# Optimization experiments

Hardware: AMD Instinct MI355X
Metric: run time of the kernel (lower is better)

Reference implementation:

```python
import math
import jax, jax.numpy as jnp
from jax import lax
import numpy as np

D_MODEL = 2048
BATCH = 2
SEQ = 8192
DEPTH = 4

MIX_WIDTH = D_MODEL
N_MIXERS = 4
GROUP_WIDTH = MIX_WIDTH // N_MIXERS
HEAD_DIM = 128
N_HEADS = GROUP_WIDTH // HEAD_DIM
LRU_BLOCKS = 8
LRU_BLOCK_DIM = GROUP_WIDTH // LRU_BLOCKS
LRU_C = 8.0
SHORT_CONV = 4
FFN_CONV = 3
D_FF = ((8 * D_MODEL // 3 + 255) // 256) * 256
FOX_BLOCK = 128
GDN_CHUNK = 64
DILATED_PAIRS = ((128, 1), (512, 4), (2048, 16))
EPS = 1e-6
NEG_INF = -1e30

IN_SIZES = (GROUP_WIDTH, GROUP_WIDTH,
            3 * GROUP_WIDTH, N_HEADS,
            3 * GROUP_WIDTH, GROUP_WIDTH, N_HEADS, N_HEADS,
            3 * GROUP_WIDTH)
IN_COLS = sum(IN_SIZES)


def rmsnorm(x, gain):
    xf = x.astype(jnp.float32)
    y = xf * lax.rsqrt(jnp.mean(xf * xf, axis=-1, keepdims=True) + EPS)
    return (y * gain).astype(x.dtype)


def group_rmsnorm(y, gain, group):
    B, T, W = y.shape
    yg = y.astype(jnp.float32).reshape(B, T, W // group, group)
    yg = yg * lax.rsqrt(jnp.mean(yg * yg, axis=-1, keepdims=True) + EPS)
    return yg.reshape(B, T, W) * gain


def causal_dwconv(x, w, b=None):
    K = w.shape[0]
    T = x.shape[1]
    xp = jnp.pad(x, ((0, 0), (K - 1, 0), (0, 0)))
    y = sum(xp[:, k:k + T, :] * w[k] for k in range(K))
    return y if b is None else y + b


def split_cols(z, sizes):
    idx = np.cumsum(sizes)[:-1].tolist()
    return jnp.split(z, idx, axis=-1)


def to_heads(z):
    B, T, W = z.shape
    return z.reshape(B, T, W // HEAD_DIM, HEAD_DIM).transpose(0, 2, 1, 3)


def from_heads(z):
    B, H, T, d = z.shape
    return z.transpose(0, 2, 1, 3).reshape(B, T, H * d)


def l2norm(t):
    return t * lax.rsqrt(jnp.sum(t * t, axis=-1, keepdims=True) + EPS)


def rg_lru(xa, conv_w, conv_b, wa, ba, wx, bx, lam):
    B, T, W = xa.shape
    xc = causal_dwconv(xa, conv_w, conv_b).astype(jnp.float32)
    xb = xc.reshape(B, T, LRU_BLOCKS, LRU_BLOCK_DIM)
    r = jax.nn.sigmoid(jnp.einsum('btnc,ncd->btnd', xb, wa).reshape(B, T, W) + ba)
    i = jax.nn.sigmoid(jnp.einsum('btnc,ncd->btnd', xb, wx).reshape(B, T, W) + bx)
    log_a = -LRU_C * r * jax.nn.softplus(-lam)
    a = jnp.exp(log_a)
    u = jnp.sqrt(-jnp.expm1(2.0 * log_a)) * (i * xc)

    def combine(left, right):
        a_l, h_l = left
        a_r, h_r = right
        return a_l * a_r, a_r * h_l + h_r

    _, h = lax.associative_scan(combine, (a, u), axis=1)
    return h


def forgetting_attention(q, k, v, log_f):
    B, H, T, hd = q.shape
    nb = T // FOX_BLOCK
    c = jnp.cumsum(log_f, axis=-1)
    q = q * hd ** -0.5
    qb = jnp.moveaxis(q.reshape(B, H, nb, FOX_BLOCK, hd), 2, 0)
    cb = jnp.moveaxis(c.reshape(B, H, nb, FOX_BLOCK), 2, 0)
    starts = jnp.arange(nb) * FOX_BLOCK
    kpos = jnp.arange(T)

    def block(args):
        q_blk, c_blk, start = args
        s = jnp.einsum('bhqd,bhkd->bhqk', q_blk, k).astype(jnp.float32)
        s = s + c_blk[..., :, None] - c[..., None, :]
        qpos = start + jnp.arange(FOX_BLOCK)
        s = jnp.where(kpos[None, :] <= qpos[:, None], s, NEG_INF)
        p = jax.nn.softmax(s, axis=-1)
        return jnp.einsum('bhqk,bhkd->bhqd', p.astype(v.dtype), v)

    o = lax.map(block, (qb, cb, starts))
    return jnp.moveaxis(o, 0, 2).reshape(B, H, T, hd)


def gated_delta_rule(q, k, v, g, beta):
    B, H, T, dk = q.shape
    dv = v.shape[-1]
    C = GDN_CHUNK
    N = T // C
    q = q * dk ** -0.5
    qc = q.reshape(B, H, N, C, dk)
    kc = k.reshape(B, H, N, C, dk)
    vc = v.reshape(B, H, N, C, dv)
    bc = beta.reshape(B, H, N, C)
    gc = jnp.cumsum(g.reshape(B, H, N, C), axis=-1)
    tril = jnp.tril(jnp.ones((C, C), bool))
    strict = jnp.tril(jnp.ones((C, C), bool), -1)
    diff = gc[..., :, None] - gc[..., None, :]
    decay = jnp.where(tril, jnp.exp(jnp.where(tril, diff, 0.0)), 0.0)
    kbeta = kc * bc[..., None]
    vbeta = vc * bc[..., None]
    kk = jnp.einsum('bhnid,bhnjd->bhnij', kbeta, kc) * decay
    a_mat = jnp.where(strict, kk, 0.0) + jnp.eye(C, dtype=jnp.float32)
    rhs = jnp.concatenate([vbeta, kbeta * jnp.exp(gc)[..., None]], axis=-1)
    sol = lax.linalg.triangular_solve(a_mat, rhs, left_side=True, lower=True, unit_diagonal=True)
    u, w = sol[..., :dv], sol[..., dv:]
    qk = jnp.where(tril, jnp.einsum('bhnid,bhnjd->bhnij', qc, kc) * decay, 0.0)
    xs = tuple(jnp.moveaxis(t, 2, 0) for t in (qc, kc, u, w, qk, gc))

    def step(S, inp):
        q_i, k_i, u_i, w_i, qk_i, g_i = inp
        v_new = u_i - jnp.einsum('bhcd,bhde->bhce', w_i, S)
        o_inter = jnp.einsum('bhcd,bhde->bhce', q_i * jnp.exp(g_i)[..., None], S)
        o = o_inter + jnp.einsum('bhij,bhje->bhie', qk_i, v_new)
        g_last = g_i[..., -1:]
        S = S * jnp.exp(g_last)[..., None] + jnp.einsum(
            'bhcd,bhce->bhde', k_i * jnp.exp(g_last - g_i)[..., None], v_new)
        return S, o

    S0 = jnp.zeros((B, H, dk, dv), jnp.float32)
    _, o = lax.scan(step, S0, xs)
    return jnp.moveaxis(o, 0, 2).reshape(B, H, T, dv)


def gated_deltanet(qkv, z, beta_logit, alpha_logit, conv_w, a_log, dt_bias, norm_g):
    qkv = jax.nn.silu(causal_dwconv(qkv, conv_w)).astype(jnp.float32)
    q, k, v = [to_heads(t) for t in jnp.split(qkv, 3, axis=-1)]
    q, k = l2norm(q), l2norm(k)
    beta = jax.nn.sigmoid(beta_logit.astype(jnp.float32)).transpose(0, 2, 1)
    g = (-jnp.exp(a_log) * jax.nn.softplus(alpha_logit.astype(jnp.float32) + dt_bias)).transpose(0, 2, 1)
    o = gated_delta_rule(q, k, v, g, beta)
    o = o * lax.rsqrt(jnp.mean(o * o, axis=-1, keepdims=True) + EPS) * norm_g
    o = o * jax.nn.silu(to_heads(z).astype(jnp.float32))
    return from_heads(o)


def window_attention_lse(q, k, v, span):
    *lead, L, hd = q.shape
    nl = len(lead)
    n = -(-L // span)
    padw = [(0, 0)] * nl + [(0, n * span - L), (0, 0)]

    def blocks(t):
        return jnp.pad(t, padw).reshape(*lead, n, span, hd)

    def with_prev(t):
        prev = jnp.pad(t, [(0, 0)] * nl + [(1, 0), (0, 0), (0, 0)])[..., :-1, :, :]
        return jnp.concatenate([prev, t], axis=-2)

    qb = blocks(q * hd ** -0.5)
    kk = with_prev(blocks(k))
    vv = with_prev(blocks(v))
    s = jnp.einsum('...nqd,...nkd->...nqk', qb, kk).astype(jnp.float32)
    i = jnp.arange(span)[:, None]
    j = jnp.arange(2 * span)[None, :]
    dist = i + span - j
    key_pos = jnp.arange(n)[:, None, None] * span - span + j
    mask = (dist >= 0) & (dist <= span) & (key_pos >= 0)
    s = jnp.where(mask, s, NEG_INF)
    m = jnp.max(s, axis=-1, keepdims=True)
    p = jnp.exp(s - m)
    den = jnp.sum(p, axis=-1, keepdims=True)
    out = jnp.einsum('...nqk,...nkd->...nqd', p.astype(v.dtype), vv) / den.astype(v.dtype)
    lse = (m + jnp.log(den))[..., 0]
    out = out.reshape(*lead, n * span, hd)[..., :L, :]
    lse = lse.reshape(*lead, n * span)[..., :L]
    return out, lse


def dilated_branch(q, k, v, window, dil):
    B, H, T, hd = q.shape
    Td = T // dil

    def to_res(t):
        return t.reshape(B, H, Td, dil, hd).swapaxes(2, 3)

    o, lse = window_attention_lse(to_res(q), to_res(k), to_res(v), window // dil)
    return o.swapaxes(2, 3).reshape(B, H, T, hd), lse.swapaxes(2, 3).reshape(B, H, T)


def dilated_attention(q, k, v):
    outs, lses = [], []
    for window, dil in DILATED_PAIRS:
        o, lse = dilated_branch(q, k, v, window, dil)
        outs.append(o)
        lses.append(lse)
    wts = jax.nn.softmax(jnp.stack(lses), axis=0)
    return jnp.einsum('gbht,gbhtd->bhtd', wts.astype(q.dtype), jnp.stack(outs))


def conv_ffn(h, w_up, conv_w, conv_b, w_down):
    u = causal_dwconv(h @ w_up, conv_w, conv_b)
    up, gate = jnp.split(u, 2, axis=-1)
    return (jax.nn.silu(gate) * up) @ w_down


def setup_inputs(seed: int = 0) -> dict:
    key = jax.random.key(seed)
    ks = iter(jax.random.split(key, 32))
    f32 = jnp.float32

    def nrm(shape, scale):
        return scale * jax.random.normal(next(ks), shape, f32)

    def gain(shape):
        return 1.0 + 0.02 * jax.random.normal(next(ks), shape, f32)

    res_scale = (2 * DEPTH) ** -0.5
    x = jax.random.normal(next(ks), (BATCH, SEQ, D_MODEL), f32)
    norm_mix = gain((DEPTH, D_MODEL))
    w_in = nrm((DEPTH, D_MODEL, IN_COLS), D_MODEL ** -0.5)
    lru_conv_w = nrm((DEPTH, SHORT_CONV, GROUP_WIDTH), SHORT_CONV ** -0.5)
    lru_conv_b = nrm((DEPTH, GROUP_WIDTH), 0.01)
    lru_wa = nrm((DEPTH, LRU_BLOCKS, LRU_BLOCK_DIM, LRU_BLOCK_DIM), LRU_BLOCK_DIM ** -0.5)
    lru_ba = nrm((DEPTH, GROUP_WIDTH), 0.01)
    lru_wx = nrm((DEPTH, LRU_BLOCKS, LRU_BLOCK_DIM, LRU_BLOCK_DIM), LRU_BLOCK_DIM ** -0.5)
    lru_bx = nrm((DEPTH, GROUP_WIDTH), 0.01)
    a_c = jax.random.uniform(next(ks), (DEPTH, GROUP_WIDTH), f32, 0.9, 0.999)
    a_base = a_c ** (1.0 / LRU_C)
    lru_lambda = jnp.log(a_base) - jnp.log1p(-a_base)
    fox_f_bias = 3.0 + nrm((DEPTH, N_HEADS), 0.5)
    gdn_conv_w = nrm((DEPTH, SHORT_CONV, 3 * GROUP_WIDTH), SHORT_CONV ** -0.5)
    gdn_a_log = jnp.log(jax.random.uniform(next(ks), (DEPTH, N_HEADS), f32, 1.0, 16.0))
    dt = jnp.exp(jax.random.uniform(next(ks), (DEPTH, N_HEADS), f32, math.log(1e-3), math.log(1e-1)))
    gdn_dt_bias = dt + jnp.log(-jnp.expm1(-dt))
    gdn_norm = gain((DEPTH, HEAD_DIM))
    norm_a = gain((DEPTH, GROUP_WIDTH))
    norm_b = gain((DEPTH, GROUP_WIDTH))
    norm_d = gain((DEPTH, GROUP_WIDTH))
    w_out = nrm((DEPTH, MIX_WIDTH, D_MODEL), MIX_WIDTH ** -0.5 * res_scale)
    norm_ffn = gain((DEPTH, D_MODEL))
    ffn_w_up = nrm((DEPTH, D_MODEL, 2 * D_FF), D_MODEL ** -0.5)
    ffn_conv_w = nrm((DEPTH, FFN_CONV, 2 * D_FF), FFN_CONV ** -0.5)
    ffn_conv_b = nrm((DEPTH, 2 * D_FF), 0.01)
    ffn_w_down = nrm((DEPTH, D_FF, D_MODEL), D_FF ** -0.5 * res_scale)
    norm_final = gain((D_MODEL,))
    return {"x": x, "norm_mix": norm_mix, "w_in": w_in,
            "lru_conv_w": lru_conv_w, "lru_conv_b": lru_conv_b,
            "lru_wa": lru_wa, "lru_ba": lru_ba, "lru_wx": lru_wx, "lru_bx": lru_bx,
            "lru_lambda": lru_lambda, "fox_f_bias": fox_f_bias,
            "gdn_conv_w": gdn_conv_w, "gdn_a_log": gdn_a_log, "gdn_dt_bias": gdn_dt_bias,
            "gdn_norm": gdn_norm, "norm_a": norm_a, "norm_b": norm_b, "norm_d": norm_d,
            "w_out": w_out, "norm_ffn": norm_ffn, "ffn_w_up": ffn_w_up,
            "ffn_conv_w": ffn_conv_w, "ffn_conv_b": ffn_conv_b, "ffn_w_down": ffn_w_down,
            "norm_final": norm_final}

# ... rest of the reference not shown
```

## Files before the change

### kernel.hip

```cpp
#include <hip/hip_runtime.h>
#include <hip/hip_cooperative_groups.h>
#include <cstdio>
#include <cstdint>
namespace cg = cooperative_groups;
namespace pg8 {
#define PG8_LAS __attribute__((address_space(3)))
typedef unsigned short bf16_t;
typedef short bf16x8 __attribute__((ext_vector_type(8)));
typedef float f32x4 __attribute__((ext_vector_type(4)));
typedef unsigned u32x4 __attribute__((ext_vector_type(4)));
constexpr int BM = 256, BK = 64, HALF = 128, HTB = HALF * BK * 2  , STAGE_BYTES = 8 * HTB, NXCD = 8, WGM = 8;

__host__ __device__ __forceinline__ int lds_byte(int r, int c) { const int st = (r >> 4) * 2 + (c >> 5), rr = r & 15, cc = c & 31, ob = rr * 64 + cc * 2; return st * 1024 + (ob ^ (((ob >> 9) & 1) << 5)); }
__host__ __device__ __forceinline__ void stage_rc(int b, int& R, int& C) { const int st = b / 1024, sb = b % 1024, swz = sb ^ (((sb >> 9) & 1) << 5); R = (st >> 1) * 16 + swz / 64; C = (st & 1) * 32 + (swz % 64) / 2; }
__host__ __device__ __forceinline__ int perm32(int rho) { const int n = rho >> 4, i = rho & 15; return 8 * (i >> 2) + 4 * n + (i & 3); }

struct Unit { int pm, pn; };
struct Gemm { const bf16_t* A; const bf16_t* Bt; int M, N, K; };

struct StaticOrder {
    int nM, nN, nwg, G, c;
    __host__ __device__ void init(int M, int N, int G_, int c_) { nM = M / BM; nN = N / BM; nwg = nM * nN; G = G_; c = c_; }
    __host__ __device__ bool next(int i, Unit& u) const {
        const long L = (long)i * G + c; if (L >= nwg) return false;
// ... 535 lines not shown
            const float bl = GL[(m0 + tid) * 16 + 4 + hh], al = GL[(m0 + tid) * 16 + 8 + hh];
            const float g = -__expf(P.in(12)[l * 4 + hh]) * softplusf_(al + P.in(13)[l * 4 + hh]);
            float sc = g;
#pragma unroll
            for (int o = 1; o < 64; o <<= 1) { const float nn = __shfl_up(sc, o); if (lane >= o) sc += nn; }
            gcs[tid] = sc; eg[tid] = __expf(sc); bet[tid] = sigmoidf_(bl);
        }
    }
    __syncthreads();
    {
        const int row = tid >> 2, j = tid & 3; LAS float* base = (row < 64) ? (Qf + row * 132) : (Kf + (row - 64) * 132);
        float ss = 0.f;
#pragma unroll 8
        for (int e = 0; e < 32; ++e) { const float x = base[4 * e + j]; ss += x * x; }
        ss += __shfl_xor(ss, 1); ss += __shfl_xor(ss, 2);
        const float rn = rsqrtf(ss + EPS) * ((row < 64) ? 0.08838834764831845f : 1.0f);
#pragma unroll 8
        for (int e = 0; e < 32; ++e) base[4 * e + j] *= rn;
    }
    __syncthreads();
    {
        const int ti = tid >> 3, tj = tid & 7;
        float akk[8], aqk[8];
#pragma unroll
        for (int jj = 0; jj < 8; ++jj) { akk[jj] = 0.f; aqk[jj] = 0.f; }
        for (int d = 0; d < 128; d += 4) {
            const f32x4 ki = *(const LAS f32x4*)(Kf + ti * 132 + d), qi = *(const LAS f32x4*)(Qf + ti * 132 + d);
#pragma unroll
            for (int jj = 0; jj < 8; ++jj) {
                const f32x4 kj = *(const LAS f32x4*)(Kf + (8 * jj + tj) * 132 + d);
                akk[jj] += (ki.x * kj.x + ki.y * kj.y) + (ki.z * kj.z + ki.w * kj.w);
                aqk[jj] += (qi.x * kj.x + qi.y * kj.y) + (qi.z * kj.z + qi.w * kj.w);
            }
        }
        const float gi = gcs[ti], bi = bet[ti];
#pragma unroll
        for (int jj = 0; jj < 8; ++jj) {
            const int j = 8 * jj + tj;
            const float dec = (j <= ti) ? __expf(gi - gcs[j]) : 0.f;
            KK[ti * 68 + j] = (j < ti) ? akk[jj] * bi * dec : 0.f;
            QKm[ti * 68 + j] = (j <= ti) ? aqk[jj] * dec : 0.f;
        }
    }
    __syncthreads();
    unsigned char* rec = P.ws() + WS_GREC + (size_t)unit * GREC_BYTES;
    {
#pragma unroll
        for (int it = 0; it < 2; ++it) {
            const int chunk = tid + it * NTHR, c = chunk >> 4, p0 = (chunk & 15) * 8; const float e = eg[c]; float v[8];
#pragma unroll
            for (int j = 0; j < 8; ++j) v[j] = Qf[c * 132 + (p0 & ~31) + perm32((p0 & 31) + j)] * e;
            u32x4 o; o.x = pk2(v[0], v[1]); o.y = pk2(v[2], v[3]); o.z = pk2(v[4], v[5]); o.w = pk2(v[6], v[7]);
            *(u32x4*)(rec + 16384 + (size_t)(c * 128 + p0) * 2) = o;
        }
        {
            const int i = tid >> 3, p0 = (tid & 7) * 8; float v[8];
#pragma unroll
            for (int j = 0; j < 8; ++j) v[j] = QKm[i * 68 + (p0 & ~31) + perm32((p0 & 31) + j)];
            u32x4 o; o.x = pk2(v[0], v[1]); o.y = pk2(v[2], v[3]); o.z = pk2(v[4], v[5]); o.w = pk2(v[6], v[7]);
            *(u32x4*)(rec + 32768 + (size_t)(i * 64 + p0) * 2) = o;
        }
        const float glast = gcs[63];
#pragma unroll
        for (int it = 0; it < 2; ++it) {
            const int chunk = tid + it * NTHR, dk = chunk & 127, p0 = (chunk >> 7) * 8; float v[8];
#pragma unroll
            for (int j = 0; j < 8; ++j) { const int c = (p0 & ~31) + perm32((p0 & 31) + j); v[j] = Kf[c * 132 + dk] * __expf(glast - gcs[c]); }
            u32x4 o; o.x = pk2(v[0], v[1]); o.y = pk2(v[2], v[3]); o.z = pk2(v[4], v[5]); o.w = pk2(v[6], v[7]);
            *(u32x4*)(rec + 40960 + (size_t)(dk * 64 + p0) * 2) = o;
        }
        if (tid == 0) ((float*)(P.ws() + WS_GLAST))[unit] = __expf(glast);
    }
    if (tid < 256) {
        const int col = tid; float sol[64];
        if (col < 128) {
#pragma unroll
            for (int j = 0; j < 64; ++j) sol[j] = Vf[j * 132 + col] * bet[j];
        } else {
#pragma unroll
            for (int j = 0; j < 64; ++j) sol[j] = Kf[j * 132 + (col - 128)] * bet[j] * eg[j];
        }
#pragma unroll
        for (int i = 1; i < 64; ++i) {
            float acc = sol[i];
#pragma unroll
            for (int j4 = 0; j4 < (i + 3) / 4; ++j4) {
                const f32x4 kk = *(const LAS f32x4*)(KK + i * 68 + 4 * j4);
                acc -= kk.x * sol[4 * j4 + 0]; acc -= kk.y * sol[4 * j4 + 1]; acc -= kk.z * sol[4 * j4 + 2]; acc -= kk.w * sol[4 * j4 + 3];
            }
            sol[i] = acc;
        }
        if (col < 128) {
            float* U = (float*)(P.ws() + WS_GU) + (size_t)unit * 8192;
#pragma unroll
            for (int i = 0; i < 64; ++i) U[i * 128 + col] = sol[i];
        } else {
            const int dk = col - 128; const int pos = (dk & ~31) + invperm32(dk & 31);
            bf16_t* Wp = (bf16_t*)rec;
#pragma unroll
            for (int i = 0; i < 64; ++i) Wp[i * 128 + pos] = (bf16_t)f2bf(-sol[i]);
        }
    }
    __syncthreads();
}

constexpr int AT_KSTR = 272, AT_VSTR = 320;
constexpr int AT_KBUF = 64 * AT_KSTR, AT_VBUF = 64 * AT_VSTR;
constexpr int AT_K0 = 0, AT_V0 = 2 * AT_KBUF, AT_C0 = AT_V0 + 2 * AT_VBUF;

__device__ __forceinline__ s16x4 vtr(const LAS unsigned char* p) {
    typedef short v4i16_t __attribute__((ext_vector_type(4)));
    return __builtin_bit_cast(s16x4, __builtin_amdgcn_ds_read_tr16_b64_v4i16((LAS v4i16_t*)p));
}

template <int MODE>
__device__ __forceinline__ void attn_unit(const Ctx& P, int l, LAS unsigned char* lds, int tid, int wave, int lane,
                                          int b, int hh, int dil, int res, int m0, int branch) {
    const bf16_t* Z = (const bf16_t*)(P.ws() + WS_Z);
    const int qcol = (MODE == 0 ? ZC_BQ : ZC_DQ) + hh * 128, kcol = (MODE == 0 ? ZC_BK : ZC_DK) + hh * 128, vcol = (MODE == 0 ? ZC_BV : ZC_DV) + hh * 128;
    const size_t rowbase = (size_t)b * T + res;
    const float* FC = (const float*)(P.ws() + WS_FOXC) + (size_t)(b * 4 + hh) * T;
    const int ql = lane & 31, hi = lane >> 5;
    const int mq_lo = m0 + 32 * wave, mq = mq_lo + ql, mq_hi = mq_lo + 31;
    const int kt_lo = (MODE == 0) ? 0 : ((m0 >= 128 ? m0 - 128 : 0) >> 6), kt_hi = (m0 >> 6) + 3;
    constexpr float SC2 = 0.08838834764831845f * 1.4426950408889634f, L2E = 1.4426950408889634f;

    bf16x8 qf[8];
    {
        const bf16_t* qp = Z + (rowbase + (size_t)mq * dil) * NZ + qcol + 8 * hi;
#pragma unroll
        for (int ks = 0; ks < 8; ++ks) qf[ks] = *(const bf16x8*)(qp + 16 * ks);
    }
    float cq2 = 0.f;
    if (MODE == 0) cq2 = FC[mq] * L2E;

    const int srow = tid >> 3, spart = tid & 7;
    u32x4 kr0, kr1, vr0, vr1; float cr = 0.f;
    auto gload = [&](int kt) {
        const int mk = 64 * kt + srow;
        const bf16_t* rp = Z + (rowbase + (size_t)mk * dil) * NZ;
        kr0 = *(const u32x4*)(rp + kcol + spart * 16); kr1 = *(const u32x4*)(rp + kcol + spart * 16 + 8);
        vr0 = *(const u32x4*)(rp + vcol + spart * 16); vr1 = *(const u32x4*)(rp + vcol + spart * 16 + 8);
        if (MODE == 0 && tid < 64) cr = FC[64 * kt + tid] * L2E;
    };
    auto lstore = [&](int buf) {
        LAS unsigned char* kb = lds + AT_K0 + buf * AT_KBUF + srow * AT_KSTR + spart * 32;
        *(LAS u32x4*)kb = kr0; *(LAS u32x4*)(kb + 16) = kr1;
        LAS unsigned char* vb = lds + AT_V0 + buf * AT_VBUF + srow * AT_VSTR + spart * 32;
        *(LAS u32x4*)vb = vr0; *(LAS u32x4*)(vb + 16) = vr1;
        if (MODE == 0 && tid < 64) ((LAS float*)(lds + AT_C0))[buf * 64 + tid] = cr;
    };

    f32x16 O[4];
#pragma unroll
    for (int mt = 0; mt < 4; ++mt)
#pragma unroll
        for (int r = 0; r < 16; ++r) O[mt][r] = 0.f;
    float m_run = -INFINITY, l_run = 0.f;

    __syncthreads();
    gload(kt_lo); lstore(0);
    __syncthreads();

    const int gq = lane >> 4, li = lane & 15, tq = li >> 2, tp = li & 3;
    const int vbase_lane = (4 * (gq >> 1) + tq) * AT_VSTR + (16 * (gq & 1) + 4 * tp) * 2;

    for (int kt = kt_lo; kt <= kt_hi; ++kt) {
        const int buf = (kt - kt_lo) & 1;
        if (kt < kt_hi) gload(kt + 1);
        const bool need = (MODE == 0) ? (64 * kt <= mq_hi) : ((64 * kt + 63 >= mq_lo - 128) && (64 * kt <= mq_hi));
        if (need) {
            const LAS unsigned char* kb = lds + AT_K0 + buf * AT_KBUF + ql * AT_KSTR + hi * 16;
            f32x16 p0, p1;
// ... 39 lines not shown
                }
            }
            mx = fmaxf(mx, __shfl_xor(mx, 32));
            const float m_new = fmaxf(m_run, mx);
            const float m_use = (m_new == -INFINITY) ? 0.f : m_new;
            const float alpha = __builtin_amdgcn_exp2f(m_run - m_use);
            float ls = 0.f;
#pragma unroll
            for (int r = 0; r < 16; ++r) { p0[r] = __builtin_amdgcn_exp2f(p0[r] - m_use); p1[r] = __builtin_amdgcn_exp2f(p1[r] - m_use); ls += p0[r] + p1[r]; }
            const float m_run_prev = m_run;
            l_run = l_run * alpha + ls; m_run = m_new;
            if (!__all(m_new == m_run_prev)) {
#pragma unroll
            for (int mt = 0; mt < 4; ++mt)
#pragma unroll
                for (int r = 0; r < 16; ++r) O[mt][r] *= alpha;
            }
            bf16x8 pf[4];
#pragma unroll
            for (int s = 0; s < 4; ++s) {
                u32x4 w;
                if (s < 2) { w.x = pk2(p0[8 * s + 0], p0[8 * s + 1]); w.y = pk2(p0[8 * s + 2], p0[8 * s + 3]); w.z = pk2(p0[8 * s + 4], p0[8 * s + 5]); w.w = pk2(p0[8 * s + 6], p0[8 * s + 7]); }
                else { const int s2 = s - 2; w.x = pk2(p1[8 * s2 + 0], p1[8 * s2 + 1]); w.y = pk2(p1[8 * s2 + 2], p1[8 * s2 + 3]); w.z = pk2(p1[8 * s2 + 4], p1[8 * s2 + 5]); w.w = pk2(p1[8 * s2 + 6], p1[8 * s2 + 7]); }
                pf[s] = __builtin_bit_cast(bf16x8, w);
            }
            const LAS unsigned char* vb = lds + AT_V0 + buf * AT_VBUF + vbase_lane;
#pragma unroll
            for (int mt = 0; mt < 4; ++mt)
#pragma unroll
                for (int s = 0; s < 4; ++s) {
                    const s16x4 lo = vtr(vb + (16 * s) * AT_VSTR + mt * 64);
                    const s16x4 hi4 = vtr(vb + (16 * s + 8) * AT_VSTR + mt * 64);
                    const bf16x8 vf = {lo[0], lo[1], lo[2], lo[3], hi4[0], hi4[1], hi4[2], hi4[3]};
                    O[mt] = __builtin_amdgcn_mfma_f32_32x32x16_bf16(vf, pf[s], O[mt], 0, 0, 0);
                }
        }
        if (kt < kt_hi) lstore(buf ^ 1);
        __syncthreads();
    }
    const float l_tot = l_run + __shfl_xor(l_run, 32);
    const float inv = 1.0f / l_tot;
    const size_t orow = rowbase + (size_t)mq * dil;
    if (MODE == 0) {
        float ss = 0.f;
#pragma unroll
        for (int mt = 0; mt < 4; ++mt)
#pragma unroll
            for (int r = 0; r < 16; ++r) { O[mt][r] *= inv; ss += O[mt][r] * O[mt][r]; }
        ss += __shfl_xor(ss, 32);
        const float rn = rsqrtf(ss * (1.0f / 128.0f) + EPS);
        const float* nb = P.in(16) + l * 512 + hh * 128;
        bf16_t* yp = (bf16_t*)(P.ws() + WS_Y) + orow * DM + 512 + hh * 128;
#pragma unroll
        for (int mt = 0; mt < 4; ++mt)
#pragma unroll
            for (int a = 0; a < 4; ++a) {
                const int dv = 32 * mt + 8 * a + 4 * hi; const f32x4 g = *(const f32x4*)(nb + dv);
                u32x2 w; w.x = pk2(O[mt][4 * a + 0] * rn * g.x, O[mt][4 * a + 1] * rn * g.y); w.y = pk2(O[mt][4 * a + 2] * rn * g.z, O[mt][4 * a + 3] * rn * g.w);
                *(u32x2*)(yp + dv) = w;
            }
    } else {
        bf16_t* op = (bf16_t*)(P.ws() + WS_OD) + ((size_t)branch * M + orow) * 512 + hh * 128;
#pragma unroll
        for (int mt = 0; mt < 4; ++mt)
#pragma unroll
            for (int a = 0; a < 4; ++a) {
                const int dv = 32 * mt + 8 * a + 4 * hi;
                u32x2 w; w.x = pk2(O[mt][4 * a + 0] * inv, O[mt][4 * a + 1] * inv); w.y = pk2(O[mt][4 * a + 2] * inv, O[mt][4 * a + 3] * inv);
                *(u32x2*)(op + dv) = w;
            }
        if (hi == 0) ((float*)(P.ws() + WS_LSE))[((size_t)branch * M + orow) * 4 + hh] = (m_run + __builtin_amdgcn_logf(l_tot)) * 0.6931471805599453f;
    }
}

constexpr int GS_WP = 0, GS_QP = 64 * 272, GS_QK = 2 * 64 * 272, GS_KT = GS_QK + 64 * 144, GS_BUF = GS_KT + 128 * 144;
__device__ __forceinline__ void gdn_seq_unit(const Ctx& P, int l, int unit, LAS unsigned char* lds, int tid, int wave, int lane) {
    const int bh = unit >> 2, dvb = 32 * (unit & 3) + 16 * wave; const bool active = wave < 2;
    const int b = bh >> 2, hh = bh & 3;
    const unsigned char* recs = P.ws() + WS_GREC + (size_t)bh * 128 * GREC_BYTES;
    const float* Ug = (const float*)(P.ws() + WS_GU) + (size_t)bh * 128 * 8192;
    const float* GLv = (const float*)(P.ws() + WS_GLAST) + bh * 128;
    float* OC = (float*)(P.ws() + WS_OC);
    const int fr = lane & 15, g = lane >> 4;
    int soff[7];
#pragma unroll
    for (int i = 0; i < 7; ++i) {
        const int q = tid + i * NTHR; int off;
        if (q < 1024) off = GS_WP + (q >> 4) * 272 + (q & 15) * 16;
        else if (q < 2048) off = GS_QP + ((q - 1024) >> 4) * 272 + (q & 15) * 16;
        else if (q < 2560) off = GS_QK + ((q - 2048) >> 3) * 144 + (q & 7) * 16;
        else off = GS_KT + ((q - 2560) >> 3) * 144 + (q & 7) * 16;
        soff[i] = off;
    }
    u32x4 stg;
    const unsigned lane_off = (unsigned)tid * 16u;
#define GS_LOAD(n_, i_) stg = *(const u32x4*)((recs + (size_t)(n_) * GREC_BYTES + (size_t)(i_) * 8192) + lane_off)
#define GS_STORE(buf_, i_) *(LAS u32x4*)(lds + (buf_) * GS_BUF + soff[i_]) = stg
#define GS_PF(i_) do { if (n < 127) { if ((i_) > 0) GS_STORE(buf ^ 1, (i_) - 1); GS_LOAD(n + 1, (i_)); } } while (0)
    f32x4 S[8];
#pragma unroll
    for (int i = 0; i < 8; ++i) S[i] = (f32x4){0.f, 0.f, 0.f, 0.f};
    __syncthreads();
#pragma unroll
    for (int i = 0; i < 7; ++i) { GS_LOAD(0, i); GS_STORE(0, i); }
    __syncthreads();
    for (int n = 0; n < 128; ++n) {
        const int buf = n & 1;
        if (active) {
        GS_PF(0);
        const LAS unsigned char* base = lds + buf * GS_BUF;
        const float* U = Ug + (size_t)n * 8192;
        f32x4 vn[4];
#pragma unroll
        for (int mt = 0; mt < 4; ++mt)
#pragma unroll
            for (int i = 0; i < 4; ++i) vn[mt][i] = U[(16 * mt + 4 * g + i) * 128 + dvb + fr];
        const float gl = GLv[n];
        bf16x8 sb[4];
#pragma unroll
        for (int s = 0; s < 4; ++s) {
            u32x4 w; w.x = pk2(S[2 * s][0], S[2 * s][1]); w.y = pk2(S[2 * s][2], S[2 * s][3]); w.z = pk2(S[2 * s + 1][0], S[2 * s + 1][1]); w.w = pk2(S[2 * s + 1][2], S[2 * s + 1][3]);
            sb[s] = __builtin_bit_cast(bf16x8, w);
        }
        f32x4 oa[4];
#pragma unroll
        for (int mt = 0; mt < 4; ++mt) {
            oa[mt] = (f32x4){0.f, 0.f, 0.f, 0.f};
            __builtin_amdgcn_sched_barrier(0);
            if (mt == 1) GS_PF(1);
            if (mt == 3) GS_PF(2);
#pragma unroll
            for (int s = 0; s < 4; ++s) {
                const bf16x8 aw = *(const LAS bf16x8*)(base + GS_WP + (16 * mt + fr) * 272 + (32 * s + 8 * g) * 2);
                const bf16x8 aq = *(const LAS bf16x8*)(base + GS_QP + (16 * mt + fr) * 272 + (32 * s + 8 * g) * 2);
                vn[mt] = __builtin_amdgcn_mfma_f32_16x16x32_bf16(aw, sb[s], vn[mt], 0, 0, 0);
                oa[mt] = __builtin_amdgcn_mfma_f32_16x16x32_bf16(aq, sb[s], oa[mt], 0, 0, 0);
            }
        }
        bf16x8 vb[2];
#pragma unroll
        for (int s = 0; s < 2; ++s) {
            u32x4 w; w.x = pk2(vn[2 * s][0], vn[2 * s][1]); w.y = pk2(vn[2 * s][2], vn[2 * s][3]); w.z = pk2(vn[2 * s + 1][0], vn[2 * s + 1][1]); w.w = pk2(vn[2 * s + 1][2], vn[2 * s + 1][3]);
            vb[s] = __builtin_bit_cast(bf16x8, w);
        }
        GS_PF(3);
        __builtin_amdgcn_sched_barrier(0);
#pragma unroll
        for (int mt = 0; mt < 4; ++mt)
#pragma unroll
            for (int s = 0; s < 2; ++s) {
                const bf16x8 a = *(const LAS bf16x8*)(base + GS_QK + (16 * mt + fr) * 144 + (32 * s + 8 * g) * 2);
                oa[mt] = __builtin_amdgcn_mfma_f32_16x16x32_bf16(a, vb[s], oa[mt], 0, 0, 0);
            }
        {
            float* op = OC + ((size_t)b * T + n * 64) * 512 + hh * 128 + dvb + fr;
#pragma unroll
            for (int mt = 0; mt < 4; ++mt)
#pragma unroll
                for (int i = 0; i < 4; ++i) op[(size_t)(16 * mt + 4 * g + i) * 512] = oa[mt][i];
        }
        GS_PF(4);
#pragma unroll
        for (int dt = 0; dt < 8; ++dt) {
            __builtin_amdgcn_sched_barrier(0);
            if (dt == 3) GS_PF(5);
            if (dt == 6) GS_PF(6);
            S[dt] = S[dt] * gl;
#pragma unroll
            for (int s = 0; s < 2; ++s) {
                const bf16x8 a = *(const LAS bf16x8*)(base + GS_KT + (16 * dt + fr) * 144 + (32 * s + 8 * g) * 2);
                S[dt] = __builtin_amdgcn_mfma_f32_16x16x32_bf16(a, vb[s], S[dt], 0, 0, 0);
            }
        }
        } else {
#pragma unroll
            for (int i = 0; i < 7; ++i) GS_PF(i);
        }
        if (n < 127) GS_STORE(buf ^ 1, 6);
        __syncthreads();
    }
#undef GS_LOAD
#undef GS_STORE
#undef GS_PF
}

__device__ __forceinline__ void lru_final_unit(const Ctx& P, int l, int unit, int tid, int wave, int lane) {
    const bf16_t* Z = (const bf16_t*)(P.ws() + WS_Z);
    const float* LA = (const float*)(P.ws() + WS_LRUA); const float* LU = (const float*)(P.ws() + WS_LRUU); const float* AGG = (const float*)(P.ws() + WS_LAGG);
    bf16_t* Y = (bf16_t*)(P.ws() + WS_Y);
    const int b = unit >> 7, ck = unit & 127; const size_t m0 = (size_t)b * T + ck * 64; const int ch = tid;
    float h = 0.f;
    for (int j = 0; j < ck; ++j) { const float a = AGG[((size_t)(b * 128 + j) * 2 + 0) * 512 + ch], hh2 = AGG[((size_t)(b * 128 + j) * 2 + 1) * 512 + ch]; h = a * h + hh2; }
    const float gn = P.in(15)[l * 512 + ch];
#pragma unroll 4
    for (int t = 0; t < 64; ++t) {
        const float a = LA[(m0 + t) * 512 + ch], u = LU[(m0 + t) * 512 + ch];
        h = a * h + u;
        const float ss = wave_sum(h * h);
        const float gate = bf2f(Z[(m0 + t) * NZ + ZC_AG + ch]);
        const float y = h * rsqrtf(ss * (1.0f / 64.0f) + EPS) * gn * gelu_tanh(gate);
        Y[(m0 + t) * DM + ch] = (bf16_t)f2bf(y);
    }
}

__device__ __forceinline__ void finalize_phase(const Ctx& P, int l, int wave, int lane, int bid, int nblk) {
    const bf16_t* Z = (const bf16_t*)(P.ws() + WS_Z); const float* OC = (const float*)(P.ws() + WS_OC);
    const bf16_t* OD = (const bf16_t*)(P.ws() + WS_OD); const float* LSE = (const float*)(P.ws() + WS_LSE);
    bf16_t* Y = (bf16_t*)(P.ws() + WS_Y);
    const float gc0 = P.in(14)[l * 128 + 2 * lane], gc1 = P.in(14)[l * 128 + 2 * lane + 1];
    for (int task = bid * 8 + wave; task < M * 4; task += nblk * 8) {
        const size_t m = task >> 2; const int hh = task & 3;
        {
            const float o0 = OC[m * 512 + hh * 128 + 2 * lane], o1 = OC[m * 512 + hh * 128 + 2 * lane + 1];
            const float rn = rsqrtf(wave_sum(o0 * o0 + o1 * o1) * (1.0f / 128.0f) + EPS);
            const unsigned zz = *(const unsigned*)(Z + m * NZ + ZC_CZ + hh * 128 + 2 * lane);
            const float z0 = bflo(zz), z1 = bfhi(zz);
            *(unsigned*)(Y + m * DM + 1024 + hh * 128 + 2 * lane) = pk2(o0 * rn * gc0 * siluf_(z0), o1 * rn * gc1 * siluf_(z1));
        }
        {
            const float l0 = LSE[((size_t)0 * M + m) * 4 + hh], l1 = LSE[((size_t)1 * M + m) * 4 + hh], l2 = LSE[((size_t)2 * M + m) * 4 + hh];
            const float mx = fmaxf(l0, fmaxf(l1, l2));
            float w0 = __expf(l0 - mx), w1 = __expf(l1 - mx), w2 = __expf(l2 - mx);
            const float inv = 1.0f / (w0 + w1 + w2); w0 *= inv; w1 *= inv; w2 *= inv;
            const unsigned a0 = *(const unsigned*)(OD + ((size_t)0 * M + m) * 512 + hh * 128 + 2 * lane);
            const unsigned a1 = *(const unsigned*)(OD + ((size_t)1 * M + m) * 512 + hh * 128 + 2 * lane);
            const unsigned a2 = *(const unsigned*)(OD + ((size_t)2 * M + m) * 512 + hh * 128 + 2 * lane);
            const float o0 = w0 * bflo(a0) + w1 * bflo(a1) + w2 * bflo(a2), o1 = w0 * bfhi(a0) + w1 * bfhi(a1) + w2 * bfhi(a2);
            const float rn = rsqrtf(wave_sum(o0 * o0 + o1 * o1) * (1.0f / 128.0f) + EPS);
            const float g0 = P.in(17)[l * 512 + hh * 128 + 2 * lane], g1 = P.in(17)[l * 512 + hh * 128 + 2 * lane + 1];
            *(unsigned*)(Y + m * DM + 1536 + hh * 128 + 2 * lane) = pk2(o0 * rn * g0, o1 * rn * g1);
        }
    }
}

__device__ __forceinline__ void ffn_act_phase(const Ctx& P, int l, int tid, int bid, int nblk) {
    const bf16_t* U = (const bf16_t*)(P.ws() + WS_U); bf16_t* ACT = (bf16_t*)(P.ws() + WS_ACT);
    const float* cw = P.in(21) + (size_t)l * 3 * NFF2; const float* cb = P.in(22) + (size_t)l * NFF2;
    constexpr int CG = DFF / 8, RUN = 32, NRUN = M / RUN;
    for (int item = bid * NTHR + tid; item < CG * NRUN; item += nblk * NTHR) {
        const int cg8 = item % CG, run = item / CG; const int c0 = cg8 * 8; const size_t mstart = (size_t)run * RUN; const int tin = (int)(mstart % T);
        float wu[3][8], wg[3][8], bu[8], bg[8];
#pragma unroll
        for (int k = 0; k < 3; ++k)
#pragma unroll
            for (int e = 0; e < 8; ++e) { wu[k][e] = cw[k * NFF2 + c0 + e]; wg[k][e] = cw[k * NFF2 + DFF + c0 + e]; }
#pragma unroll
        for (int e = 0; e < 8; ++e) { bu[e] = cb[c0 + e]; bg[e] = cb[DFF + c0 + e]; }
        u32x4 u2 = {0, 0, 0, 0}, u1 = {0, 0, 0, 0}, g2 = {0, 0, 0, 0}, g1 = {0, 0, 0, 0};
        if (tin > 0) {
            u2 = *(const u32x4*)(U + (mstart - 2) * NFF2 + c0); u1 = *(const u32x4*)(U + (mstart - 1) * NFF2 + c0);
            g2 = *(const u32x4*)(U + (mstart - 2) * NFF2 + DFF + c0); g1 = *(const u32x4*)(U + (mstart - 1) * NFF2 + DFF + c0);
        }
        for (int t = 0; t < RUN; ++t) {
            const u32x4 u0 = *(const u32x4*)(U + (mstart + t) * NFF2 + c0), g0 = *(const u32x4*)(U + (mstart + t) * NFF2 + DFF + c0);
            float r[8];
#pragma unroll
            for (int q = 0; q < 4; ++q) {
                const float up0 = bu[2 * q] + wu[0][2 * q] * bflo(u2[q]) + wu[1][2 * q] * bflo(u1[q]) + wu[2][2 * q] * bflo(u0[q]);
                const float up1 = bu[2 * q + 1] + wu[0][2 * q + 1] * bfhi(u2[q]) + wu[1][2 * q + 1] * bfhi(u1[q]) + wu[2][2 * q + 1] * bfhi(u0[q]);
                const float ga0 = bg[2 * q] + wg[0][2 * q] * bflo(g2[q]) + wg[1][2 * q] * bflo(g1[q]) + wg[2][2 * q] * bflo(g0[q]);
                const float ga1 = bg[2 * q + 1] + wg[0][2 * q + 1] * bfhi(g2[q]) + wg[1][2 * q + 1] * bfhi(g1[q]) + wg[2][2 * q + 1] * bfhi(g0[q]);
                r[2 * q] = siluf_(ga0) * up0; r[2 * q + 1] = siluf_(ga1) * up1;
            }
            u32x4 o; o.x = pk2(r[0], r[1]); o.y = pk2(r[2], r[3]); o.z = pk2(r[4], r[5]); o.w = pk2(r[6], r[7]);
            *(u32x4*)(ACT + (mstart + t) * DFF + c0) = o;
            u2 = u1; u1 = u0; g2 = g1; g1 = g0;
        }
    }
}

#ifndef N_LAYERS_RUN
#define N_LAYERS_RUN DEPTH
#endif
constexpr int D_NUNITS = 32 + 256 + 768 + 256;

__global__ void __launch_bounds__(NTHR, 2) fwd_megakernel(Params KP) {
    extern __shared__ __attribute__((aligned(16))) unsigned char lds_raw[];
    LAS unsigned char* lds0 = (LAS unsigned char*)lds_raw;
    cg::grid_group grid = cg::this_grid();
    const int tid = threadIdx.x, lane = tid & 63, wave = __builtin_amdgcn_readfirstlane(tid >> 6);
    const int bid = blockIdx.x, nblk = gridDim.x;
    volatile LAS int* misc = (volatile LAS int*)(lds0 + LDS_MISC);
    if (threadIdx.x < 16) misc[threadIdx.x] = 0;
    __syncthreads();
// ... 25 lines not shown
#endif
    grid.sync();

    for (int l0 = 0; l0 < N_LAYERS_RUN; ++l0) {
#define FRESH() LAS unsigned char* lds = lds0; asm volatile("" : "+v"(lds)); int l = l0; asm volatile("" : "+s"(l)); int tid = threadIdx.x; asm volatile("" : "+v"(tid)); const int lane = tid & 63, wave = __builtin_amdgcn_readfirstlane(tid >> 6); (void)lane; (void)wave; (void)l;
#ifndef SK_A
        { FRESH()
        norm_phase<true>(l == 0 ? P.in(0) : XP, l == 0 ? XP : nullptr, P.in(1) + l * DM, (bf16_t*)(WSP + WS_HB), (const float*)(WSP + WS_WG) + (size_t)l * 12 * DM,
                         (float*)(WSP + WS_GL), lds, tid, wave, lane, bid, nblk);
#ifdef DUP_A
        norm_phase<true>(l == 0 ? P.in(0) : XP, l == 0 ? XP : nullptr, P.in(1) + l * DM, (bf16_t*)(WSP + WS_HB), (const float*)(WSP + WS_WG) + (size_t)l * 12 * DM, (float*)(WSP + WS_GL), lds, tid, wave, lane, bid, nblk);
#endif
        }
#endif
        GSYNC();
#ifndef SK_B
        { FRESH()
            pg8::Gemm g{(const bf16_t*)(WSP + WS_HB), (const bf16_t*)(WSP + WS_WIN) + (size_t)l * NZ * DM, M, NZ, DM};
            pg8::StaticOrder S; S.init(M, NZ, nblk, bid);
            pg8::EpiBf16<0> E{(bf16_t*)(WSP + WS_Z), NZ, nullptr, 0, 0, 1.f};
            pg8::gemm_phase<pg8::EpiBf16<0>, pg8::StaticOrder, true, true>(lds, g, S, E);
#ifdef DUP_B
            __syncthreads();
            pg8::gemm_phase<pg8::EpiBf16<0>, pg8::StaticOrder, true, true>(lds, g, S, E);
#endif
        }
#endif
        GSYNC();
#ifdef DUP_C
        for (int pass = 0; pass < 2; ++pass)
#endif
        for (int u = bid; u < 1024 + 256 + 8; u += nblk) { FRESH()
#ifndef SK_C3
            if (u < 1024) gdn_prep_unit(P, l, u, lds, tid, wave, lane); else
#endif
#ifndef SK_C1
            if (u >= 1024 && u < 1280) { __syncthreads(); lru_chunk_unit(P, l, u - 1024, lds, tid, wave, lane); __syncthreads(); } else
#endif
#ifndef SK_C2
            if (u >= 1280) fox_cumsum_unit(P, l, u - 1280, lds, tid, wave, lane);
#else
            {}
#endif
        }
        GSYNC();
        {
#ifdef DUP_D
            for (int pass = 0; pass < 2; ++pass) {
            unsigned* ctr = (unsigned*)(WSP + WS_CTL) + 64 * (1 + l0) + 16 * pass;
#else
            {
            unsigned* ctr = (unsigned*)(WSP + WS_CTL) + 64 * (1 + l0);
#endif
            for (;;) {
                __syncthreads();
                if (threadIdx.x == 0) misc[0] = (int)atomicAdd(ctr, 1u);
                __syncthreads();
                const int u = misc[0];
                if (u >= D_NUNITS) break;
                FRESH()
#ifndef SK_D1
                if (u < 32) gdn_seq_unit(P, l, u, lds, tid, wave, lane); else
#endif
#ifndef SK_D2
                if (u >= 32 && u < 288) { const int i = u - 32; attn_unit<0>(P, l, lds, tid, wave, lane, (i & 7) >> 2, i & 3, 1, 0, (31 - (i >> 3)) * 256, 0); } else
#endif
#ifndef SK_D3
                if (u >= 288 && u < 1056) {
                    const int i = u - 288; const int bh = i & 7, j = i >> 3;
                    const int br = j >> 5, k = j & 31;
                    const int dil = (br == 0) ? 1 : (br == 1 ? 4 : 16);
                    const int nqb = 32 / dil;
                    const int res = k / nqb, qb = k % nqb;
                    attn_unit<1>(P, l, lds, tid, wave, lane, bh >> 2, bh & 3, dil, res, qb * 256, br);
                } else
#endif
#ifndef SK_D4
                if (u >= 1056) lru_final_unit(P, l, u - 1056, tid, wave, lane);
#else
                {}
#endif
            }
            }
        }
        GSYNC();
#ifndef SK_E
        { FRESH() finalize_phase(P, l, wave, lane, bid, nblk);
#ifdef DUP_E
          finalize_phase(P, l, wave, lane, bid, nblk);
#endif
        }
#endif
        GSYNC();
#ifndef SK_F
        { FRESH()
            pg8::Gemm g{(const bf16_t*)(WSP + WS_Y), (const bf16_t*)(WSP + WS_WOUT) + (size_t)l * DM * DM, M, DM, DM};
            pg8::StaticOrder S; S.init(M, DM, nblk, bid);
            EpiResAdd E{XP, DM};
            pg8::gemm_phase<EpiResAdd, pg8::StaticOrder, true, true>(lds, g, S, E);
#ifdef DUP_F
            __syncthreads();
            EpiResAdd E2{(float*)(WSP + WS_ACT), DM};
            pg8::gemm_phase<EpiResAdd, pg8::StaticOrder, true, true>(lds, g, S, E2);
#endif
        }
#endif
        GSYNC();
#ifndef SK_G
        { FRESH() norm_phase<false>(XP, nullptr, P.in(19) + l * DM, (bf16_t*)(WSP + WS_HB), nullptr, nullptr, lds, tid, wave, lane, bid, nblk);
#ifdef DUP_G
          norm_phase<false>(XP, nullptr, P.in(19) + l * DM, (bf16_t*)(WSP + WS_HB), nullptr, nullptr, lds, tid, wave, lane, bid, nblk);
#endif
        }
#endif
        GSYNC();
#ifndef SK_H
        { FRESH()
            pg8::Gemm g{(const bf16_t*)(WSP + WS_HB), (const bf16_t*)(WSP + WS_WUP) + (size_t)l * NFF2 * DM, M, NFF2, DM};
            pg8::StaticOrder S; S.init(M, NFF2, nblk, bid);
            pg8::EpiBf16<0> E{(bf16_t*)(WSP + WS_U), NFF2, nullptr, 0, 0, 1.f};
            pg8::gemm_phase<pg8::EpiBf16<0>, pg8::StaticOrder, true, true>(lds, g, S, E);
#ifdef DUP_H
            __syncthreads();
            pg8::gemm_phase<pg8::EpiBf16<0>, pg8::StaticOrder, true, true>(lds, g, S, E);
#endif
        }
#endif
        GSYNC();
#ifndef SK_I
        { FRESH() ffn_act_phase(P, l, tid, bid, nblk);
#ifdef DUP_I
          ffn_act_phase(P, l, tid, bid, nblk);
#endif
        }
#endif
        GSYNC();
#ifndef SK_J
        { FRESH()
            pg8::Gemm g{(const bf16_t*)(WSP + WS_ACT), (const bf16_t*)(WSP + WS_WDN) + (size_t)l * DM * DFF, M, DM, DFF};
            pg8::StaticOrder S; S.init(M, DM, nblk, bid);
            EpiResAdd E{XP, DM};
            pg8::gemm_phase<EpiResAdd, pg8::StaticOrder, true, true>(lds, g, S, E);
#ifdef DUP_J
            __syncthreads();
            EpiResAdd E2{(float*)(WSP + WS_Z), DM};
            pg8::gemm_phase<EpiResAdd, pg8::StaticOrder, true, true>(lds, g, S, E2);
#endif
        }
#endif
        GSYNC();
    }
#ifndef SK_FN
    { int tid = threadIdx.x; asm volatile("" : "+v"(tid)); const int lane = tid & 63, wave = __builtin_amdgcn_readfirstlane(tid >> 6);
      final_norm_phase(XP, P.in(24), wave, lane, bid, nblk); }
#endif
}

extern "C" void kernel_launch(void* const* d_in, const int* in_sizes, int n_in, void* d_out, int out_size, void* d_ws, size_t ws_size, hipStream_t stream) {
    static int grid_blocks = 0;
    if (grid_blocks == 0) {
        if (n_in != 25 || ws_size < WS_END) { fprintf(stderr, "kernel_launch: unexpected inputs (n_in %d, ws %zu < %zu)\n", n_in, ws_size, (size_t)WS_END); grid_blocks = -1; return; }
        int dev = 0, cus = 0, per_cu = 0;
        (void)hipGetDevice(&dev);
        (void)hipDeviceGetAttribute(&cus, hipDeviceAttributeMultiprocessorCount, dev);
        if (hipFuncSetAttribute((const void*)fwd_megakernel, hipFuncAttributeMaxDynamicSharedMemorySize, LDS_BYTES) != hipSuccess) { fprintf(stderr, "kernel_launch: hipFuncSetAttribute failed\n"); grid_blocks = -1; return; }
        if (hipOccupancyMaxActiveBlocksPerMultiprocessor(&per_cu, (const void*)fwd_megakernel, NTHR, LDS_BYTES) != hipSuccess || per_cu < 1) { fprintf(stderr, "kernel_launch: occupancy query says %d\n", per_cu); per_cu = 1; }
// ... 14 lines not shown
```

Before: 10.72 ms.

## Warp-specialize GDN sequential scan loads and batch LRU/triangular-solve reductions

The GDN sequential unit now dedicates the idle waves to loading the next chunk records into the LDS double buffer with two-step-ahead prefetch, instead of interleaving prefetch in the compute waves. The compute waves prefetch U and glast one step ahead and fuse the state update MFMAs into the same s loop. The triangular solve uses four independent accumulators to shorten its dependency chain. The LRU final unit batches loads and shuffle reductions eight timesteps at a time. A DUP_SUB debug path is also added, but it is off by default. The extra register arrays (stg[10], un) raise register pressure, and regrouping the solve sums changes floating-point rounding order.

```diff
diff --git a/kernel.hip b/kernel.hip
--- a/kernel.hip
+++ b/kernel.hip
@@ -641,13 +641,13 @@
         }
 #pragma unroll
         for (int i = 1; i < 64; ++i) {
-            float acc = sol[i];
+            float acc0 = 0.f, acc1 = 0.f, acc2 = 0.f, acc3 = 0.f;
 #pragma unroll
             for (int j4 = 0; j4 < (i + 3) / 4; ++j4) {
                 const f32x4 kk = *(const LAS f32x4*)(KK + i * 68 + 4 * j4);
-                acc -= kk.x * sol[4 * j4 + 0]; acc -= kk.y * sol[4 * j4 + 1]; acc -= kk.z * sol[4 * j4 + 2]; acc -= kk.w * sol[4 * j4 + 3];
-            }
-            sol[i] = acc;
+                acc0 += kk.x * sol[4 * j4 + 0]; acc1 += kk.y * sol[4 * j4 + 1]; acc2 += kk.z * sol[4 * j4 + 2]; acc3 += kk.w * sol[4 * j4 + 3];
+            }
+            sol[i] = sol[i] - ((acc0 + acc1) + (acc2 + acc3));
         }
         if (col < 128) {
             float* U = (float*)(P.ws() + WS_GU) + (size_t)unit * 8192;
@@ -853,40 +853,41 @@
     const float* GLv = (const float*)(P.ws() + WS_GLAST) + bh * 128;
     float* OC = (float*)(P.ws() + WS_OC);
     const int fr = lane & 15, g = lane >> 4;
-    int soff[7];
-#pragma unroll
-    for (int i = 0; i < 7; ++i) {
-        const int q = tid + i * NTHR; int off;
-        if (q < 1024) off = GS_WP + (q >> 4) * 272 + (q & 15) * 16;
-        else if (q < 2048) off = GS_QP + ((q - 1024) >> 4) * 272 + (q & 15) * 16;
-        else if (q < 2560) off = GS_QK + ((q - 2048) >> 3) * 144 + (q & 7) * 16;
-        else off = GS_KT + ((q - 2560) >> 3) * 144 + (q & 7) * 16;
-        soff[i] = off;
-    }
-    u32x4 stg;
-    const unsigned lane_off = (unsigned)tid * 16u;
-#define GS_LOAD(n_, i_) stg = *(const u32x4*)((recs + (size_t)(n_) * GREC_BYTES + (size_t)(i_) * 8192) + lane_off)
-#define GS_STORE(buf_, i_) *(LAS u32x4*)(lds + (buf_) * GS_BUF + soff[i_]) = stg
-#define GS_PF(i_) do { if (n < 127) { if ((i_) > 0) GS_STORE(buf ^ 1, (i_) - 1); GS_LOAD(n + 1, (i_)); } } while (0)
+    const int it = tid - 128;
+    u32x4 stg[10];
+#define GS_OFF(q_) (((q_) < 1024) ? (GS_WP + ((q_) >> 4) * 272 + ((q_) & 15) * 16) : (((q_) < 2048) ? (GS_QP + (((q_) - 1024) >> 4) * 272 + ((q_) & 15) * 16) : (((q_) < 2560) ? (GS_QK + (((q_) - 2048) >> 3) * 144 + ((q_) & 7) * 16) : (GS_KT + (((q_) - 2560) >> 3) * 144 + ((q_) & 7) * 16))))
+#define GS_LOADALL(n_) do { const u32x4* src_ = (const u32x4*)(recs + (size_t)(n_) * GREC_BYTES); _Pragma("unroll") for (int i_ = 0; i_ < 10; ++i_) { const int q_ = it + 384 * i_; if (q_ < 3584) stg[i_] = src_[q_]; } } while (0)
+#define GS_STOREALL(buf_) do { _Pragma("unroll") for (int i_ = 0; i_ < 10; ++i_) { const int q_ = it + 384 * i_; if (q_ < 3584) *(LAS u32x4*)(lds + (buf_) * GS_BUF + GS_OFF(q_)) = stg[i_]; } } while (0)
     f32x4 S[8];
 #pragma unroll
     for (int i = 0; i < 8; ++i) S[i] = (f32x4){0.f, 0.f, 0.f, 0.f};
     __syncthreads();
-#pragma unroll
-    for (int i = 0; i < 7; ++i) { GS_LOAD(0, i); GS_STORE(0, i); }
+    if (!active) { GS_LOADALL(0); GS_STOREALL(0); GS_LOADALL(1); }
+    f32x4 un[4]; float gln = 0.f;
+    if (active) {
+#pragma unroll
+        for (int mt = 0; mt < 4; ++mt)
+#pragma unroll
+            for (int i = 0; i < 4; ++i) un[mt][i] = Ug[(16 * mt + 4 * g + i) * 128 + dvb + fr];
+        gln = GLv[0];
+    }
     __syncthreads();
     for (int n = 0; n < 128; ++n) {
         const int buf = n & 1;
         if (active) {
-        GS_PF(0);
         const LAS unsigned char* base = lds + buf * GS_BUF;
-        const float* U = Ug + (size_t)n * 8192;
         f32x4 vn[4];
 #pragma unroll
-        for (int mt = 0; mt < 4; ++mt)
-#pragma unroll
-            for (int i = 0; i < 4; ++i) vn[mt][i] = U[(16 * mt + 4 * g + i) * 128 + dvb + fr];
-        const float gl = GLv[n];
+        for (int mt = 0; mt < 4; ++mt) vn[mt] = un[mt];
+        const float gl = gln;
+        if (n < 127) {
+            const float* U = Ug + (size_t)(n + 1) * 8192;
+#pragma unroll
+            for (int mt = 0; mt < 4; ++mt)
+#pragma unroll
+                for (int i = 0; i < 4; ++i) un[mt][i] = U[(16 * mt + 4 * g + i) * 128 + dvb + fr];
+            gln = GLv[n + 1];
+        }
         bf16x8 sb[4];
 #pragma unroll
         for (int s = 0; s < 4; ++s) {
@@ -895,13 +896,11 @@
         }
         f32x4 oa[4];
 #pragma unroll
-        for (int mt = 0; mt < 4; ++mt) {
-            oa[mt] = (f32x4){0.f, 0.f, 0.f, 0.f};
-            __builtin_amdgcn_sched_barrier(0);
-            if (mt == 1) GS_PF(1);
-            if (mt == 3) GS_PF(2);
-#pragma unroll
-            for (int s = 0; s < 4; ++s) {
+        for (int mt = 0; mt < 4; ++mt) oa[mt] = (f32x4){0.f, 0.f, 0.f, 0.f};
+#pragma unroll
+        for (int s = 0; s < 4; ++s) {
+#pragma unroll
+            for (int mt = 0; mt < 4; ++mt) {
                 const bf16x8 aw = *(const LAS bf16x8*)(base + GS_WP + (16 * mt + fr) * 272 + (32 * s + 8 * g) * 2);
                 const bf16x8 aq = *(const LAS bf16x8*)(base + GS_QP + (16 * mt + fr) * 272 + (32 * s + 8 * g) * 2);
                 vn[mt] = __builtin_amdgcn_mfma_f32_16x16x32_bf16(aw, sb[s], vn[mt], 0, 0, 0);
@@ -914,15 +913,21 @@
             u32x4 w; w.x = pk2(vn[2 * s][0], vn[2 * s][1]); w.y = pk2(vn[2 * s][2], vn[2 * s][3]); w.z = pk2(vn[2 * s + 1][0], vn[2 * s + 1][1]); w.w = pk2(vn[2 * s + 1][2], vn[2 * s + 1][3]);
             vb[s] = __builtin_bit_cast(bf16x8, w);
         }
-        GS_PF(3);
-        __builtin_amdgcn_sched_barrier(0);
-#pragma unroll
-        for (int mt = 0; mt < 4; ++mt)
-#pragma unroll
-            for (int s = 0; s < 2; ++s) {
+#pragma unroll
+        for (int dt = 0; dt < 8; ++dt) S[dt] = S[dt] * gl;
+#pragma unroll
+        for (int s = 0; s < 2; ++s) {
+#pragma unroll
+            for (int mt = 0; mt < 4; ++mt) {
                 const bf16x8 a = *(const LAS bf16x8*)(base + GS_QK + (16 * mt + fr) * 144 + (32 * s + 8 * g) * 2);
                 oa[mt] = __builtin_amdgcn_mfma_f32_16x16x32_bf16(a, vb[s], oa[mt], 0, 0, 0);
             }
+#pragma unroll
+            for (int dt = 0; dt < 8; ++dt) {
+                const bf16x8 a = *(const LAS bf16x8*)(base + GS_KT + (16 * dt + fr) * 144 + (32 * s + 8 * g) * 2);
+                S[dt] = __builtin_amdgcn_mfma_f32_16x16x32_bf16(a, vb[s], S[dt], 0, 0, 0);
+            }
+        }
         {
             float* op = OC + ((size_t)b * T + n * 64) * 512 + hh * 128 + dvb + fr;
 #pragma unroll
@@ -930,29 +935,15 @@
 #pragma unroll
                 for (int i = 0; i < 4; ++i) op[(size_t)(16 * mt + 4 * g + i) * 512] = oa[mt][i];
         }
-        GS_PF(4);
-#pragma unroll
-        for (int dt = 0; dt < 8; ++dt) {
-            __builtin_amdgcn_sched_barrier(0);
-            if (dt == 3) GS_PF(5);
-            if (dt == 6) GS_PF(6);
-            S[dt] = S[dt] * gl;
-#pragma unroll
-            for (int s = 0; s < 2; ++s) {
-                const bf16x8 a = *(const LAS bf16x8*)(base + GS_KT + (16 * dt + fr) * 144 + (32 * s + 8 * g) * 2);
-                S[dt] = __builtin_amdgcn_mfma_f32_16x16x32_bf16(a, vb[s], S[dt], 0, 0, 0);
-            }
-        }
         } else {
-#pragma unroll
-            for (int i = 0; i < 7; ++i) GS_PF(i);
-        }
-        if (n < 127) GS_STORE(buf ^ 1, 6);
+            if (n + 1 < 128) GS_STOREALL(buf ^ 1);
+            if (n + 2 < 128) GS_LOADALL(n + 2);
+        }
         __syncthreads();
     }
-#undef GS_LOAD
-#undef GS_STORE
-#undef GS_PF
+#undef GS_OFF
+#undef GS_LOADALL
+#undef GS_STOREALL
 }
 
 __device__ __forceinline__ void lru_final_unit(const Ctx& P, int l, int unit, int tid, int wave, int lane) {
@@ -961,16 +952,35 @@
     bf16_t* Y = (bf16_t*)(P.ws() + WS_Y);
     const int b = unit >> 7, ck = unit & 127; const size_t m0 = (size_t)b * T + ck * 64; const int ch = tid;
     float h = 0.f;
-    for (int j = 0; j < ck; ++j) { const float a = AGG[((size_t)(b * 128 + j) * 2 + 0) * 512 + ch], hh2 = AGG[((size_t)(b * 128 + j) * 2 + 1) * 512 + ch]; h = a * h + hh2; }
+    {
+        const float* ag = AGG + (size_t)(b * 128) * 2 * 512 + ch;
+        int j = 0;
+        for (; j + 8 <= ck; j += 8) {
+            float aa[8], hh2[8];
+#pragma unroll
+            for (int q = 0; q < 8; ++q) { aa[q] = ag[(size_t)((j + q) * 2 + 0) * 512]; hh2[q] = ag[(size_t)((j + q) * 2 + 1) * 512]; }
+#pragma unroll
+            for (int q = 0; q < 8; ++q) h = aa[q] * h + hh2[q];
+        }
+        for (; j < ck; ++j) { const float a = ag[(size_t)(j * 2 + 0) * 512], h2 = ag[(size_t)(j * 2 + 1) * 512]; h = a * h + h2; }
+    }
     const float gn = P.in(15)[l * 512 + ch];
-#pragma unroll 4
-    for (int t = 0; t < 64; ++t) {
-        const float a = LA[(m0 + t) * 512 + ch], u = LU[(m0 + t) * 512 + ch];
-        h = a * h + u;
-        const float ss = wave_sum(h * h);
-        const float gate = bf2f(Z[(m0 + t) * NZ + ZC_AG + ch]);
-        const float y = h * rsqrtf(ss * (1.0f / 64.0f) + EPS) * gn * gelu_tanh(gate);
-        Y[(m0 + t) * DM + ch] = (bf16_t)f2bf(y);
+    for (int t0 = 0; t0 < 64; t0 += 8) {
+        float av[8], uv[8], gv[8], hv[8], sv[8];
+#pragma unroll
+        for (int q = 0; q < 8; ++q) { av[q] = LA[(m0 + t0 + q) * 512 + ch]; uv[q] = LU[(m0 + t0 + q) * 512 + ch]; gv[q] = bf2f(Z[(m0 + t0 + q) * NZ + ZC_AG + ch]); }
+#pragma unroll
+        for (int q = 0; q < 8; ++q) { h = av[q] * h + uv[q]; hv[q] = h; sv[q] = h * h; }
+#pragma unroll
+        for (int o = 1; o < 64; o <<= 1) {
+#pragma unroll
+            for (int q = 0; q < 8; ++q) sv[q] += __shfl_xor(sv[q], o);
+        }
+#pragma unroll
+        for (int q = 0; q < 8; ++q) {
+            const float y = hv[q] * rsqrtf(sv[q] * (1.0f / 64.0f) + EPS) * gn * gelu_tanh(gv[q]);
+            Y[(m0 + t0 + q) * DM + ch] = (bf16_t)f2bf(y);
+        }
     }
 }
 
@@ -1162,6 +1172,30 @@
 #endif
             }
             }
+#ifdef DUP_SUB
+            {
+            unsigned* ctr = (unsigned*)(WSP + WS_CTL) + 64 * (1 + l0) + 32;
+            for (;;) {
+                __syncthreads();
+                if (threadIdx.x == 0) misc[0] = (int)atomicAdd(ctr, 1u);
+                __syncthreads();
+                const int u = misc[0] + DUP_SUB_LO;
+                if (u >= DUP_SUB_HI) break;
+                FRESH()
+                if (u < 32) gdn_seq_unit(P, l, u, lds, tid, wave, lane);
+                else if (u < 288) { const int i = u - 32; attn_unit<0>(P, l, lds, tid, wave, lane, (i & 7) >> 2, i & 3, 1, 0, (31 - (i >> 3)) * 256, 0); }
+                else if (u < 1056) {
+                    const int i = u - 288; const int bh = i & 7, j = i >> 3;
+                    const int br = j >> 5, k = j & 31;
+                    const int dil = (br == 0) ? 1 : (br == 1 ? 4 : 16);
+                    const int nqb = 32 / dil;
+                    const int res = k / nqb, qb = k % nqb;
+                    attn_unit<1>(P, l, lds, tid, wave, lane, bh >> 2, bh & 3, dil, res, qb * 256, br);
+                }
+                else lru_final_unit(P, l, u - 1056, tid, wave, lane);
+            }
+            }
+#endif
         }
         GSYNC();
 #ifndef SK_E
```

Result: faster. 10.12 ms (-5.6%).
